# Performance work log

Measured on AMD Instinct MI355X. Metric: run time of the kernel, lower is better.

The kernel has to match this reference:

```python
"""Hybrid bidirectional encoder block (Hymba-style parallel head groups).

One trunk layer: macaron half-step SwiGLU FFN -> parallel head groups
[differential attention with rotary | bidirectional S5 diagonal SSM + GLU]
read from one combined input projection, concatenated into one output
projection -> macaron half-step SwiGLU FFN; final RMSNorm.
The same parameter arrays are applied to two request batches:
  x_prompt (BATCH, SEQ, D_MODEL)        -> y_prompt (BATCH, SEQ, D_MODEL)
  x_sample (DEC_BATCH, DEC_SEQ, D_MODEL) -> y_sample (DEC_BATCH, DEC_SEQ, D_MODEL)
"""
import math
import jax, jax.numpy as jnp
from jax import lax

D_MODEL = 1024
BATCH = 32
SEQ = 2048
DEPTH = 1
DEC_BATCH = 8
DEC_SEQ = 4096

ATT_HEADS = 4
ATT_QK_DIM = 64
ATT_V_DIM = 2 * ATT_QK_DIM
ATT_WIDTH = ATT_HEADS * ATT_V_DIM
QK_WIDTH = ATT_HEADS * ATT_QK_DIM
SSM_WIDTH = D_MODEL - ATT_WIDTH
SSM_GROUP = 16
SSM_GROUPS = SSM_WIDTH // SSM_GROUP
SSM_STATE = 64
MIX_WIDTH = ATT_WIDTH + SSM_WIDTH
IN_WIDTH = 4 * QK_WIDTH + ATT_WIDTH + SSM_WIDTH
D_FF = 2816
ROPE_THETA = 10000.0
Q_BLOCK = 128
NORM_EPS = 1e-6
SUBLN_EPS = 1e-5
DT_MIN = 1e-3
DT_MAX = 1e-1


def rms_norm(x, g, eps=NORM_EPS):
    xf = x.astype(jnp.float32)
    y = xf * lax.rsqrt(jnp.mean(xf * xf, axis=-1, keepdims=True) + eps)
    return (y * g.astype(jnp.float32)).astype(x.dtype)


def swiglu(x, w_gate, w_up, w_down):
    return (jax.nn.silu(x @ w_gate) * (x @ w_up)) @ w_down


def rope(x):
    L, d = x.shape[1], x.shape[-1]
    half = d // 2
    inv_freq = ROPE_THETA ** (-jnp.arange(half, dtype=jnp.float32) / half)
    ang = jnp.arange(L, dtype=jnp.float32)[:, None] * inv_freq[None, :]
    cos = jnp.cos(ang)[None, :, None, :]
    sin = jnp.sin(ang)[None, :, None, :]
    xf = x.astype(jnp.float32)
    x1, x2 = xf[..., :half], xf[..., half:]
    out = jnp.concatenate([x1 * cos - x2 * sin, x2 * cos + x1 * sin], axis=-1)
    return out.astype(x.dtype)


def diff_attention(q1, q2, k1, k2, v, lam, sub_g, lambda_init):
    B, L, H, d = q1.shape
    nb = L // Q_BLOCK
    scale = d ** -0.5

    def to_blocks(q):
        return (q * scale).reshape(B, nb, Q_BLOCK, H, d).transpose(1, 0, 2, 3, 4)

    def one_block(qs):
        qa, qb = qs
        s1 = jnp.einsum('bqhd,bkhd->bhqk', qa, k1).astype(jnp.float32)
        s2 = jnp.einsum('bqhd,bkhd->bhqk', qb, k2).astype(jnp.float32)
        p = jax.nn.softmax(s1, axis=-1) - lam * jax.nn.softmax(s2, axis=-1)
        return jnp.einsum('bhqk,bkhe->bqhe', p.astype(v.dtype), v)

    o = lax.map(one_block, (to_blocks(q1), to_blocks(q2)))
    o = o.transpose(1, 0, 2, 3, 4).reshape(B, L, H, 2 * d)
    o = rms_norm(o, sub_g, SUBLN_EPS) * (1.0 - lambda_init)
    return o.reshape(B, L, H * 2 * d)


def _ssm_combine(e1, e2):
    a1, b1 = e1
    a2, b2 = e2
    return a1 * a2, a2 * b1 + b2


def ssm_bidir(u, a_re, a_im, log_dt, b_re, b_im, c_re, c_im, d_skip):
    uf = u.astype(jnp.float32)
    uc = uf.astype(jnp.complex64)
    y = uf * d_skip.astype(jnp.float32)
    for direction, rev in enumerate((False, True)):
        lam = lax.complex(a_re[direction].astype(jnp.float32), a_im[direction].astype(jnp.float32))
        dt = jnp.exp(log_dt[direction].astype(jnp.float32))
        lam_bar = jnp.exp(lam * dt)
        b = lax.complex(b_re[direction].astype(jnp.float32), b_im[direction].astype(jnp.float32))
        b_bar = ((lam_bar - 1.0) / lam)[..., None] * b
        bu = jnp.einsum('blgh,gph->blgp', uc, b_bar)
        a = jnp.broadcast_to(lam_bar, bu.shape)
        _, h = lax.associative_scan(_ssm_combine, (a, bu), axis=1, reverse=rev)
        c = lax.complex(c_re[direction].astype(jnp.float32), c_im[direction].astype(jnp.float32))
        y = y + jnp.real(jnp.einsum('blgp,ghp->blgh', h, c))
    return y.astype(u.dtype)


def _trunk(x, ffn1_norm, ffn1_w_gate, ffn1_w_up, ffn1_w_down, mix_norm, w_in,
           lambda_q1, lambda_k1, lambda_q2, lambda_k2, attn_sub_norm,
           ssm_a_re, ssm_a_im, ssm_log_dt, ssm_b_re, ssm_b_im, ssm_c_re, ssm_c_im,
           ssm_d, ssm_w_glu, w_out, ffn2_norm, ffn2_w_gate, ffn2_w_up, ffn2_w_down,
           final_norm):
    B, L, _ = x.shape
    for l in range(DEPTH):
        h = rms_norm(x, ffn1_norm[l])
        x = x + 0.5 * swiglu(h, ffn1_w_gate[l], ffn1_w_up[l], ffn1_w_down[l])
        h = rms_norm(x, mix_norm[l])
        proj = h @ w_in[l]
        q1, q2, k1, k2, v, u = jnp.split(
            proj, [QK_WIDTH, 2 * QK_WIDTH, 3 * QK_WIDTH, 4 * QK_WIDTH, 4 * QK_WIDTH + ATT_WIDTH], axis=-1)
        heads = lambda t: t.reshape(B, L, ATT_HEADS, ATT_QK_DIM)
        q1, q2, k1, k2 = rope(heads(q1)), rope(heads(q2)), rope(heads(k1)), rope(heads(k2))
        v = v.reshape(B, L, ATT_HEADS, ATT_V_DIM)
        lambda_init = 0.8 - 0.6 * math.exp(-0.3 * l)
        lam = (jnp.exp(jnp.sum(lambda_q1[l].astype(jnp.float32) * lambda_k1[l].astype(jnp.float32)))
               - jnp.exp(jnp.sum(lambda_q2[l].astype(jnp.float32) * lambda_k2[l].astype(jnp.float32)))
               + lambda_init)
        attn_out = diff_attention(q1, q2, k1, k2, v, lam, attn_sub_norm[l], lambda_init)
        s = ssm_bidir(u.reshape(B, L, SSM_GROUPS, SSM_GROUP), ssm_a_re[l], ssm_a_im[l], ssm_log_dt[l],
                      ssm_b_re[l], ssm_b_im[l], ssm_c_re[l], ssm_c_im[l],
                      ssm_d[l].reshape(SSM_GROUPS, SSM_GROUP)).reshape(B, L, SSM_WIDTH)
        s = jax.nn.gelu(s)
        ssm_out = s * jax.nn.sigmoid(s @ ssm_w_glu[l])
        x = x + jnp.concatenate([attn_out, ssm_out], axis=-1) @ w_out[l]
        h = rms_norm(x, ffn2_norm[l])
        x = x + 0.5 * swiglu(h, ffn2_w_gate[l], ffn2_w_up[l], ffn2_w_down[l])
    return rms_norm(x, final_norm)


def setup_inputs(seed: int = 0) -> dict:
    key = jax.random.key(seed)
    ks = iter(jax.random.split(key, 40))
    f32 = jnp.float32

    def nrm(shape, std):
        return jax.random.normal(next(ks), shape, f32) * std

    def gain(shape):
        return 1.0 + nrm(shape, 0.02)

    G, P, H = SSM_GROUPS, SSM_STATE, SSM_GROUP
    n = jnp.arange(P, dtype=f32)
    a_re = -0.5 + nrm((DEPTH, 2, G, P), 0.01)
    a_im = jnp.pi * n + nrm((DEPTH, 2, G, P), 0.01)
    log_dt = jax.random.uniform(next(ks), (DEPTH, 2, G, P), f32,
                                math.log(DT_MIN), math.log(DT_MAX))
    return {
        "x_prompt": nrm((BATCH, SEQ, D_MODEL), 1.0),
        "x_sample": nrm((DEC_BATCH, DEC_SEQ, D_MODEL), 1.0),
        "ffn1_norm": gain((DEPTH, D_MODEL)),
        "ffn1_w_gate": nrm((DEPTH, D_MODEL, D_FF), D_MODEL ** -0.5),
        "ffn1_w_up": nrm((DEPTH, D_MODEL, D_FF), D_MODEL ** -0.5),
        "ffn1_w_down": nrm((DEPTH, D_FF, D_MODEL), D_FF ** -0.5),
        "mix_norm": gain((DEPTH, D_MODEL)),
        "w_in": nrm((DEPTH, D_MODEL, IN_WIDTH), D_MODEL ** -0.5),
        "lambda_q1": nrm((DEPTH, ATT_QK_DIM), 0.1),
        "lambda_k1": nrm((DEPTH, ATT_QK_DIM), 0.1),
        "lambda_q2": nrm((DEPTH, ATT_QK_DIM), 0.1),
        "lambda_k2": nrm((DEPTH, ATT_QK_DIM), 0.1),
        "attn_sub_norm": gain((DEPTH, ATT_V_DIM)),
        "ssm_a_re": a_re,
        "ssm_a_im": a_im,
        "ssm_log_dt": log_dt,
        "ssm_b_re": nrm((DEPTH, 2, G, P, H), (2 * H) ** -0.5),
        "ssm_b_im": nrm((DEPTH, 2, G, P, H), (2 * H) ** -0.5),
        "ssm_c_re": nrm((DEPTH, 2, G, H, P), (2 * P) ** -0.5),
        "ssm_c_im": nrm((DEPTH, 2, G, H, P), (2 * P) ** -0.5),
        "ssm_d": nrm((DEPTH, SSM_WIDTH), 1.0),
        "ssm_w_glu": nrm((DEPTH, SSM_WIDTH, SSM_WIDTH), SSM_WIDTH ** -0.5),
        "w_out": nrm((DEPTH, MIX_WIDTH, D_MODEL), MIX_WIDTH ** -0.5),
        "ffn2_norm": gain((DEPTH, D_MODEL)),
        "ffn2_w_gate": nrm((DEPTH, D_MODEL, D_FF), D_MODEL ** -0.5),
        "ffn2_w_up": nrm((DEPTH, D_MODEL, D_FF), D_MODEL ** -0.5),
        "ffn2_w_down": nrm((DEPTH, D_FF, D_MODEL), D_FF ** -0.5),
        "final_norm": gain((D_MODEL,)),
    }


def reference(x_prompt, x_sample, ffn1_norm, ffn1_w_gate, ffn1_w_up, ffn1_w_down, mix_norm, w_in,
              lambda_q1, lambda_k1, lambda_q2, lambda_k2, attn_sub_norm,
              ssm_a_re, ssm_a_im, ssm_log_dt, ssm_b_re, ssm_b_im, ssm_c_re, ssm_c_im,
              ssm_d, ssm_w_glu, w_out, ffn2_norm, ffn2_w_gate, ffn2_w_up, ffn2_w_down,
              final_norm):
    params = (ffn1_norm, ffn1_w_gate, ffn1_w_up, ffn1_w_down, mix_norm, w_in,
              lambda_q1, lambda_k1, lambda_q2, lambda_k2, attn_sub_norm,
              ssm_a_re, ssm_a_im, ssm_log_dt, ssm_b_re, ssm_b_im, ssm_c_re, ssm_c_im,
              ssm_d, ssm_w_glu, w_out, ffn2_norm, ffn2_w_gate, ffn2_w_up, ffn2_w_down,
              final_norm)
    y_prompt = _trunk(x_prompt, *params)
    y_sample = _trunk(x_sample, *params)
    return (y_prompt, y_sample)
```

## Files before the change

kernel.hip:

```cpp
#include <hip/hip_runtime.h>
#include <hip/hip_cooperative_groups.h>
#include <cstdio>
#include <cstdint>
namespace cg = cooperative_groups;

#ifndef MK_MULTI
#define MK_MULTI 0
#endif

#define LAS __attribute__((address_space(3)))
#define GAS __attribute__((address_space(1)))
typedef unsigned short bf16_t;
typedef short bf16x8 __attribute__((ext_vector_type(8)));
typedef short s16x4 __attribute__((ext_vector_type(4)));
typedef float f32x4 __attribute__((ext_vector_type(4)));
typedef float f32x2 __attribute__((ext_vector_type(2)));
typedef float f32x16 __attribute__((ext_vector_type(16)));
typedef unsigned u32x4 __attribute__((ext_vector_type(4)));
typedef unsigned u32x2 __attribute__((ext_vector_type(2)));

constexpr int DM = 1024, MP = 65536, MT = 98304, LPR = 2048, LSM = 4096, DFF = 2816;
constexpr int NCH = MT / 64;
constexpr int MG = 32 * NCH;
constexpr int LDU = 1280;
constexpr float C2 = 0.125f * 1.4426950408889634f;
constexpr float LOG2E = 1.4426950408889634f;

constexpr size_t MiB = (size_t)1 << 20;
constexpr size_t WS_XB = 0;
constexpr size_t WS_H = 192 * MiB;
constexpr size_t WS_Q12 = 192 * MiB;
constexpr size_t WS_K12 = 288 * MiB;
constexpr size_t WS_V = 384 * MiB;
constexpr size_t WS_UH = 480 * MiB;
constexpr size_t WS_S = 600 * MiB;
constexpr size_t WS_W1 = 720 * MiB, WS_W1D = 731 * MiB, WS_WIN = 737 * MiB, WS_WOUT = 741 * MiB, WS_WGLU = 743 * MiB, WS_W2 = 744 * MiB, WS_W2D = 755 * MiB;
constexpr size_t WS_SS = 761 * MiB;
constexpr size_t WS_ROPE = 767 * MiB;
constexpr size_t WS_BBAR = 768 * MiB;
constexpr size_t WS_SCAL = 769 * MiB;
constexpr size_t WS_END = 770 * MiB;
constexpr size_t DO_MIX = 0;
constexpr size_t DO_BTY = 192 * MiB;
constexpr size_t DO_WSM = 272 * MiB;
constexpr size_t DO_LPOW = 288 * MiB;
constexpr size_t DO_KK = 292 * MiB;

#define LDS_WAIT() asm volatile("s_waitcnt lgkmcnt(0)" ::: "memory")
#define VM_WAIT() asm volatile("s_waitcnt vmcnt(0)" ::: "memory")
#define MEMFENCE() asm volatile("" ::: "memory")

__device__ __forceinline__ int tidx() { int t = threadIdx.x; asm volatile("" : "+v"(t)); return t; }
__device__ __forceinline__ unsigned cvt_pk_bf16(float lo, float hi) { unsigned r; asm volatile("v_cvt_pk_bf16_f32 %0, %1, %2" : "=v"(r) : "v"(lo), "v"(hi)); return r; }
__device__ __forceinline__ float bf_lo(unsigned w) { return __uint_as_float(w << 16); }
__device__ __forceinline__ float bf_hi(unsigned w) { return __uint_as_float(w & 0xffff0000u); }
__device__ __forceinline__ float fast_rcp(float x) { return __builtin_amdgcn_rcpf(x); }
__device__ __forceinline__ float fast_exp2(float x) { return __builtin_amdgcn_exp2f(x); }
__device__ __forceinline__ float rinv_of(const float* ss, int row) {
    const f32x4* p = (const f32x4*)(ss + (size_t)row * 16);
    const f32x4 a = p[0], b = p[1], c = p[2], d = p[3];
    const float s = ((a.x + a.y) + (a.z + a.w)) + ((b.x + b.y) + (b.z + b.w)) + ((c.x + c.y) + (c.z + c.w)) + ((d.x + d.y) + (d.z + d.w));
    return rsqrtf(s * (1.0f / 1024.0f) + 1e-6f);
}

namespace pg8 {
constexpr int BM = 256, BK = 64, HALF = 128, HTB = HALF * BK * 2, STAGE_BYTES = 8 * HTB, NXCD = 8, WGM = 8;
__host__ __device__ __forceinline__ int lds_byte(int r, int c) { const int st = (r >> 4) * 2 + (c >> 5), rr = r & 15, cc = c & 31, ob = rr * 64 + cc * 2; return st * 1024 + (ob ^ (((ob >> 9) & 1) << 5)); }
__host__ __device__ __forceinline__ void stage_rc(int b, int& R, int& C) { const int st = b / 1024, sb = b % 1024, swz = sb ^ (((sb >> 9) & 1) << 5); R = (st >> 1) * 16 + swz / 64; C = (st & 1) * 32 + (swz % 64) / 2; }
__host__ __device__ __forceinline__ int perm32(int rho) { const int n = rho >> 4, i = rho & 15; return 8 * (i >> 2) + 4 * n + (i & 3); }
struct Unit { int pm, pn; };
struct Gemm { const bf16_t* A; const bf16_t* Bt; int M, N, K, lda, ldb, gdiv, gtiles; };
struct StaticOrder {
    int nM, nN, nwg, G, c;
    __device__ void init(int M, int N, int G_, int c_) { nM = M / BM; nN = N / BM; nwg = nM * nN; G = G_; c = c_; }
    __device__ bool next(int i, Unit& u) const {
        const long L = (long)i * G + c; if (L >= nwg) return false;
        int wgid = (int)L; { const int q = nwg / NXCD, r = nwg % NXCD, xcd = wgid % NXCD, off = wgid / NXCD; wgid = (xcd < r ? xcd * (q + 1) : r * (q + 1) + (xcd - r) * q) + off; }
        const int nig = WGM * nN, gid = wgid / nig, fm = gid * WGM, gsz = (nM - fm) < WGM ? (nM - fm) : WGM;
        u.pm = fm + ((wgid % nig) % gsz); u.pn = (wgid % nig) / gsz; return true;
    }
};
template <class Epi>
__device__ __forceinline__ void gemm_phase(LAS unsigned char* lds, const Gemm g, const StaticOrder& S, const Epi& E) {
    const int tid = tidx(), wid = __builtin_amdgcn_readfirstlane(tid >> 6), lane = tid & 63, wr = wid >> 2, wc = wid & 3, fr = lane & 15, fq = lane >> 4;
    const int K = g.K, nt = K / BK;
    unsigned voffA[2], voffB[2];
#pragma unroll
    for (int i = 0; i < 2; ++i) { int R, C; stage_rc(tid * 16 + i * 8192, R, C); const int Rb = (R & ~31) + perm32(R & 31);
        voffA[i] = (unsigned)(R * g.lda + C) * 2u; voffB[i] = (unsigned)(Rb * g.ldb + C) * 2u; }
    const size_t kstep = (size_t)(BK * 2);
    const size_t hstepA = (size_t)HALF * g.lda * 2, hstepB = (size_t)HALF * g.ldb * 2;
    const size_t tstepA = 2 * hstepA, tstepB = 2 * hstepB;
    const unsigned ldsw = (unsigned)wid * 1024u;
    const int aoff = lds_byte(wr * 64 + fr, fq * 8), boff = lds_byte(wc * 32 + fr, fq * 8);
#define PG8_BT(u) ((u).pn + (g.gdiv ? ((u).pm / g.gdiv) * g.gtiles : 0))
#define PG8_SA(b, h) (((b) * 2 + (h)) * HTB)
// ... 48 lines not shown
        if (!has_next) break;
#pragma unroll
        for (int a = 0; a < 2; ++a)
#pragma unroll
            for (int b = 0; b < 2; ++b)
#pragma unroll
                for (int m = 0; m < 4; ++m)
#pragma unroll
                    for (int n = 0; n < 2; ++n) acc[a][b][m][n] = (f32x4){0.f, 0.f, 0.f, 0.f};
        cur = nxt; cA = nA; cB = nB; ++ui;
        if (wr == 1) PG8_BAR;
    }
    PG8_WAIT_V(0);
    PG8_BAR;
#undef PG8_BT
#undef PG8_SA
#undef PG8_SB
#undef PG8_STAGE
#undef PG8_LDA
#undef PG8_LDB
#undef PG8_MMA
#undef PG8_WAIT_V
#undef PG8_WAIT_L
#undef PG8_BAR
#undef PG8_SCHED
}

typedef f32x4 Acc[2][2][4][2];

struct EpiSwiGLU {
    bf16_t* H; const float* ss;
    __device__ __forceinline__ void operator()(const Acc& acc, const Unit& u, int wr, int wc, int fr, int fq) const {
        const int row0 = u.pm * BM + wr * 64 + fr, col0 = u.pn * 128 + wc * 32 + 8 * fq;
#pragma unroll
        for (int ai = 0; ai < 2; ++ai)
#pragma unroll
            for (int m = 0; m < 4; ++m) {
                const int row = row0 + ai * HALF + m * 16; const float ri = rinv_of(ss, row);
                float hv[8];
#pragma unroll
                for (int n = 0; n < 2; ++n)
#pragma unroll
                    for (int j = 0; j < 4; ++j) { const float gt = acc[ai][0][m][n][j] * ri, up = acc[ai][1][m][n][j] * ri;
                        hv[n * 4 + j] = gt * up * fast_rcp(1.0f + fast_exp2(-gt * LOG2E)); }
                u32x4 w; w.x = cvt_pk_bf16(hv[0], hv[1]); w.y = cvt_pk_bf16(hv[2], hv[3]); w.z = cvt_pk_bf16(hv[4], hv[5]); w.w = cvt_pk_bf16(hv[6], hv[7]);
                *(u32x4*)(H + (size_t)row * DFF + col0) = w;
                if (m & 1) MEMFENCE();
            }
    }
};
struct EpiRes {
    const float* baseP; const float* baseS; const bf16_t* base16; float alpha; float* out32; bf16_t* out16; float* ss;
    __device__ __forceinline__ void operator()(const Acc& acc, const Unit& u, int wr, int wc, int fr, int fq) const {
        const int row0 = u.pm * BM + wr * 64 + fr;
#pragma unroll
        for (int ai = 0; ai < 2; ++ai)
#pragma unroll
            for (int m = 0; m < 4; ++m) {
                const int row = row0 + ai * HALF + m * 16; float sq = 0.f;
#pragma unroll
                for (int bj = 0; bj < 2; ++bj) {
                    const int col = u.pn * BM + bj * HALF + wc * 32 + 8 * fq; const size_t off = (size_t)row * DM + col;
                    f32x4 b0, b1;
                    if (base16) { const u32x4 w = *(const u32x4*)(base16 + off); b0 = (f32x4){bf_lo(w.x), bf_hi(w.x), bf_lo(w.y), bf_hi(w.y)}; b1 = (f32x4){bf_lo(w.z), bf_hi(w.z), bf_lo(w.w), bf_hi(w.w)}; }
                    else { const GAS float* bp = (u.pm < MP / BM) ? (const GAS float*)baseP + off : (const GAS float*)baseS + (off - (size_t)MP * DM); b0 = *(const GAS f32x4*)bp; b1 = *(const GAS f32x4*)(bp + 4); }
                    const f32x4 v0 = b0 + acc[ai][bj][m][0] * alpha, v1 = b1 + acc[ai][bj][m][1] * alpha;
                    sq += (v0.x * v0.x + v0.y * v0.y) + (v0.z * v0.z + v0.w * v0.w) + (v1.x * v1.x + v1.y * v1.y) + (v1.z * v1.z + v1.w * v1.w);
                    if (out32) { *(f32x4*)(out32 + off) = v0; *(f32x4*)(out32 + off + 4) = v1; }
                    if (out16) { u32x4 w; w.x = cvt_pk_bf16(v0.x, v0.y); w.y = cvt_pk_bf16(v0.z, v0.w); w.z = cvt_pk_bf16(v1.x, v1.y); w.w = cvt_pk_bf16(v1.z, v1.w); *(u32x4*)(out16 + off) = w; }
                }
                if (ss) { sq += __shfl_xor(sq, 16); sq += __shfl_xor(sq, 32); if (fq == 0) ss[(size_t)row * 16 + u.pn * 4 + wc] = sq; }
                if (m & 1) MEMFENCE();
            }
    }
};
struct EpiProj {
    const float* ss; const f32x4* rope; bf16_t *Q12, *K12, *V, *UH;
    __device__ __forceinline__ void operator()(const Acc& acc, const Unit& u, int wr, int wc, int fr, int fq) const {
        const int row0 = u.pm * BM + wr * 64 + fr; const int pn = u.pn;
#pragma unroll
        for (int ai = 0; ai < 2; ++ai)
#pragma unroll
            for (int m = 0; m < 4; ++m) {
                const int row = row0 + ai * HALF + m * 16; const float ri = rinv_of(ss, row);
                if (pn < 4) {
                    const int pos = row < MP ? (row & (LPR - 1)) : ((row - MP) & (LSM - 1));
                    const f32x4* rp = rope + ((size_t)pos * 32 + 8 * fq) / 2;
                    const float sc = (pn < 2 ? C2 : 1.0f) * ri;
                    float o1[8], o2[8];
#pragma unroll
                    for (int q = 0; q < 4; ++q) { const f32x4 cs = rp[q];
                        { const int e = 2 * q; const float x1 = acc[ai][0][m][e >> 2][e & 3] * sc, x2 = acc[ai][1][m][e >> 2][e & 3] * sc; o1[e] = x1 * cs.x - x2 * cs.y; o2[e] = x2 * cs.x + x1 * cs.y; }
                        { const int e = 2 * q + 1; const float x1 = acc[ai][0][m][e >> 2][e & 3] * sc, x2 = acc[ai][1][m][e >> 2][e & 3] * sc; o1[e] = x1 * cs.z - x2 * cs.w; o2[e] = x2 * cs.z + x1 * cs.w; } }
                    bf16_t* dst = (pn < 2 ? Q12 : K12) + (size_t)row * 512 + (pn & 1) * 256 + wc * 64 + 8 * fq;
                    u32x4 w; w.x = cvt_pk_bf16(o1[0], o1[1]); w.y = cvt_pk_bf16(o1[2], o1[3]); w.z = cvt_pk_bf16(o1[4], o1[5]); w.w = cvt_pk_bf16(o1[6], o1[7]); *(u32x4*)dst = w;
                    w.x = cvt_pk_bf16(o2[0], o2[1]); w.y = cvt_pk_bf16(o2[2], o2[3]); w.z = cvt_pk_bf16(o2[4], o2[5]); w.w = cvt_pk_bf16(o2[6], o2[7]); *(u32x4*)(dst + 32) = w;
                } else {
#pragma unroll
                    for (int bj = 0; bj < 2; ++bj) {
                        const f32x4 v0 = acc[ai][bj][m][0] * ri, v1 = acc[ai][bj][m][1] * ri;
                        u32x4 w; w.x = cvt_pk_bf16(v0.x, v0.y); w.y = cvt_pk_bf16(v0.z, v0.w); w.z = cvt_pk_bf16(v1.x, v1.y); w.w = cvt_pk_bf16(v1.z, v1.w);
                        const int c0 = (pn & 1) * 256 + bj * HALF + wc * 32 + 8 * fq;
                        if (pn < 6) *(u32x4*)(V + (size_t)row * 512 + c0) = w;
                        else { const int gq = c0 >> 4, hi0 = c0 & 15; *(u32x4*)(UH + ((size_t)gq * NCH + (row >> 6)) * LDU + (row & 63) * 16 + hi0) = w; }
                    }
                }
                if (m & 1) MEMFENCE();
            }
    }
};
struct EpiS {
    float* S;
    __device__ __forceinline__ void operator()(const Acc& acc, const Unit& u, int wr, int wc, int fr, int fq) const {
        const int row0 = u.pm * BM + wr * 64 + fr;
#pragma unroll
        for (int ai = 0; ai < 2; ++ai)
#pragma unroll
            for (int m = 0; m < 4; ++m) { const int row = row0 + ai * HALF + m * 16;
#pragma unroll
                for (int bj = 0; bj < 2; ++bj) { float* p = S + (size_t)row * 256 + bj * HALF + wc * 32 + 8 * fq; *(f32x4*)p = acc[ai][bj][m][0]; *(f32x4*)(p + 4) = acc[ai][bj][m][1]; } }
    }
};
struct EpiY {
    bf16_t* SG;
    __device__ __forceinline__ void operator()(const Acc& acc, const Unit& u, int wr, int wc, int fr, int fq) const {
        const int row0 = u.pm * BM + wr * 64 + fr;
#pragma unroll
        for (int ai = 0; ai < 2; ++ai)
#pragma unroll
            for (int m = 0; m < 4; ++m) { const int row = row0 + ai * HALF + m * 16; const int gq = row / NCH, ch = row - gq * NCH;
#pragma unroll
                for (int bj = 0; bj < 2; ++bj) {
                    const int c0 = u.pn * BM + bj * HALF + wc * 32 + 8 * fq, j = c0 >> 4, ho0 = c0 & 15;
                    float hv[8];
#pragma unroll
                    for (int e = 0; e < 8; ++e) { const float y = acc[ai][bj][m][e >> 2][e & 3]; const float z = 1.5957691216057308f * (y + 0.044715f * y * y * y);
                        hv[e] = y * fast_rcp(1.0f + fast_exp2(-z * LOG2E)); }
                    u32x4 w; w.x = cvt_pk_bf16(hv[0], hv[1]); w.y = cvt_pk_bf16(hv[2], hv[3]); w.z = cvt_pk_bf16(hv[4], hv[5]); w.w = cvt_pk_bf16(hv[6], hv[7]);
                    *(u32x4*)(SG + ((size_t)ch * 64 + j) * 512 + gq * 16 + ho0) = w;
                } }
    }
};
struct EpiGLU {
    const bf16_t* SG; bf16_t* MIX;
    __device__ __forceinline__ void operator()(const Acc& acc, const Unit& u, int wr, int wc, int fr, int fq) const {
        const int row0 = u.pm * BM + wr * 64 + fr;
#pragma unroll
        for (int ai = 0; ai < 2; ++ai)
#pragma unroll
            for (int m = 0; m < 4; ++m) { const int row = row0 + ai * HALF + m * 16;
#pragma unroll
                for (int bj = 0; bj < 2; ++bj) {
                    const int c0 = u.pn * BM + bj * HALF + wc * 32 + 8 * fq;
                    const u32x4 sw = *(const u32x4*)(SG + (size_t)row * 512 + c0);
                    const float sv[8] = {bf_lo(sw.x), bf_hi(sw.x), bf_lo(sw.y), bf_hi(sw.y), bf_lo(sw.z), bf_hi(sw.z), bf_lo(sw.w), bf_hi(sw.w)};
                    float hv[8];
#pragma unroll
                    for (int e = 0; e < 8; ++e) hv[e] = sv[e] * fast_rcp(1.0f + fast_exp2(-acc[ai][bj][m][e >> 2][e & 3] * LOG2E));
                    u32x4 w; w.x = cvt_pk_bf16(hv[0], hv[1]); w.y = cvt_pk_bf16(hv[2], hv[3]); w.z = cvt_pk_bf16(hv[4], hv[5]); w.w = cvt_pk_bf16(hv[6], hv[7]);
                    *(u32x4*)(MIX + (size_t)row * DM + 512 + c0) = w;
                }
                if (m & 1) MEMFENCE(); }
    }
};
}

namespace att {
constexpr int NW = 8, QBLK = 32, KVBLK = 64;
constexpr int SHM_V = KVBLK * 128 * 2, SHM_K = KVBLK * 64 * 2;
constexpr int OFF_V = 0, OFF_K = 2 * SHM_V, OFF_WS = OFF_K + 2 * SHM_K, OFF_ST = OFF_WS + NW * 64 * 4, LDS_BYTES = OFF_ST + 65536;
constexpr float THR = 8.f;
#define KSWZ(row, colB) ((row) * 128 + ((colB) ^ ((((row) >> 1) & 7) << 4)))
#define SBAR() __builtin_amdgcn_sched_barrier(0)
__device__ __forceinline__ int crow(int r, int hi) { return (r & 3) + 8 * (r >> 2) + 4 * hi; }
__device__ __forceinline__ void partialSM(f32x16& p0, f32x16& p1, float& m_reg, float& alpha) {
    float pmax = p0[0];
#pragma unroll
    for (int r = 1; r < 16; ++r) pmax = fmaxf(pmax, p0[r]);
#pragma unroll
    for (int r = 0; r < 16; ++r) pmax = fmaxf(pmax, p1[r]);
    { auto rr = __builtin_amdgcn_permlane32_swap(__float_as_uint(pmax), __float_as_uint(pmax), false, false); pmax = fmaxf(__uint_as_float(rr[0]), __uint_as_float(rr[1])); }
    float mn;
    if (__builtin_expect(__all(pmax - m_reg <= THR), 1)) { mn = m_reg; alpha = 1.f; }
    else { mn = fmaxf(m_reg, pmax); alpha = fast_exp2(m_reg - mn); m_reg = mn; }
#pragma unroll
    for (int r = 0; r < 16; ++r) p0[r] -= mn;
#pragma unroll
    for (int r = 0; r < 16; ++r) p1[r] -= mn;
#pragma unroll
    for (int r = 0; r < 16; ++r) p0[r] = fast_exp2(p0[r]);
}
__device__ __forceinline__ void finishSM(f32x16& p0, f32x16& p1, float alpha, float& l_reg, bf16x8& pa0, bf16x8& pa1, bf16x8& pa2, bf16x8& pa3) {
#pragma unroll
    for (int r = 0; r < 16; ++r) p1[r] = fast_exp2(p1[r]);
    float ps = 0;
// ... 229 lines not shown
            const float tr = cr * L.x - ci * L.y, ti = cr * L.y + ci * L.x; const f32x2* bb = BBAR + (size_t)(s0 + p) * 16;
#pragma unroll
            for (int e = 0; e < 16; ++e) { const f32x2 b = bb[e]; accv[e] += tr * b.x - ti * b.y; } }
        if (dir == 0 && k == 0) accv[ho] += a.in[I_SSMD][gq * 16 + ho];
        float* dst = KK + (((size_t)(gq * 2 + dir) * 64 + k) * 16 + ho) * 16;
#pragma unroll
        for (int e = 0; e < 16; e += 4) *(f32x4*)(dst + e) = (f32x4){accv[e], accv[e + 1], accv[e + 2], accv[e + 3]}; }
    bf16_t* WSM = (bf16_t*)(dob + DO_WSM);
    for (int i = gt; i < 32 * 256 * 64 * 2; i += GN) { const int half = i & 1, ii = (i >> 1) & 63, n = (i >> 7) & 255, gq = i >> 15; const int dir = n >> 7, ri = (n >> 6) & 1, p = n & 63;
        const int s = (gq * 2 + dir) * 64 + p; const f32x2 L = LPOW[(size_t)s * 65 + (dir ? ii : 63 - ii)]; const f32x2* bb = BBAR + (size_t)s * 16 + half * 8;
        float v[8];
#pragma unroll
        for (int e = 0; e < 8; ++e) { const f32x2 b = bb[e]; v[e] = ri ? (L.x * b.y + L.y * b.x) : (L.x * b.x - L.y * b.y); }
        u32x4 w; w.x = pk2(v[0], v[1]); w.y = pk2(v[2], v[3]); w.z = pk2(v[4], v[5]); w.w = pk2(v[6], v[7]);
        *(u32x4*)(WSM + ((size_t)(gq * 256 + n)) * 1024 + ii * 16 + half * 8) = w; }
    bf16_t* BTY = (bf16_t*)(dob + DO_BTY);
    for (int i = gt; i < 32 * 1024 * 32; i += GN) { const int pb = i & 7, ri = (i >> 3) & 1, dir = (i >> 4) & 1, n = (i >> 5) & 1023, gq = i >> 15; const int j = n >> 4, ho = n & 15;
        const int s0 = (gq * 2 + dir) * 64 + pb * 8; const size_t cb = ((size_t)(dir * 32 + gq) * 16 + ho) * 64 + pb * 8; const int e = dir ? 64 - j : j + 1;
        float v[8];
#pragma unroll
        for (int q = 0; q < 8; ++q) { const f32x2 L = LPOW[(size_t)(s0 + q) * 65 + e]; const float cr = cre[cb + q], ci = cim[cb + q]; v[q] = ri ? -(cr * L.y + ci * L.x) : (cr * L.x - ci * L.y); }
        u32x4 w; w.x = pk2(v[0], v[1]); w.y = pk2(v[2], v[3]); w.z = pk2(v[4], v[5]); w.w = pk2(v[6], v[7]);
        *(u32x4*)(BTY + ((size_t)(gq * 1024 + n)) * LDU + 1024 + dir * 128 + ri * 64 + pb * 8) = w; }
    bf16_t* XB = (bf16_t*)(ws + WS_XB); float* SS = (float*)(ws + WS_SS);
    for (int m = gw; m < MT; m += NGW) {
        const float* xrow = m < MP ? a.in[I_XP] + (size_t)m * DM : a.in[I_XS] + (size_t)(m - MP) * DM;
        const f32x4* xr = (const f32x4*)xrow + lane; f32x4 v[4]; float s = 0.f;
#pragma unroll
        for (int j = 0; j < 4; ++j) { v[j] = xr[64 * j]; s += (v[j].x * v[j].x + v[j].y * v[j].y) + (v[j].z * v[j].z + v[j].w * v[j].w); }
        s = wave_sum(s);
        u32x2* o8 = (u32x2*)(XB + (size_t)m * DM) + lane;
#pragma unroll
        for (int j = 0; j < 4; ++j) o8[64 * j] = (u32x2){pk2(v[j].x, v[j].y), pk2(v[j].z, v[j].w)};
        if (lane < 16) SS[(size_t)m * 16 + lane] = lane == 0 ? s : 0.f;
    }
}
__device__ __forceinline__ void phase_toeplitz(unsigned char* dob) {
    const int gt = blockIdx.x * NTHR + tidx(), GN = gridDim.x * NTHR;
    const float* KK = (const float*)(dob + DO_KK); bf16_t* BTY = (bf16_t*)(dob + DO_BTY);
    for (int it = gt; it < 32 * 1024 * 128; it += GN) { const int half = it & 1, i = (it >> 1) & 63, n = (it >> 7) & 1023, gq = it >> 17; const int j = n >> 4, ho = n & 15;
        f32x4 v0 = {0.f, 0.f, 0.f, 0.f}, v1 = v0;
        if (j >= i) { const float* s = KK + (((size_t)(gq * 2 + 0) * 64 + (j - i)) * 16 + ho) * 16 + half * 8; v0 += *(const f32x4*)s; v1 += *(const f32x4*)(s + 4); }
        if (i >= j) { const float* s = KK + (((size_t)(gq * 2 + 1) * 64 + (i - j)) * 16 + ho) * 16 + half * 8; v0 += *(const f32x4*)s; v1 += *(const f32x4*)(s + 4); }
        u32x4 w; w.x = pk2(v0.x, v0.y); w.y = pk2(v0.z, v0.w); w.z = pk2(v1.x, v1.y); w.w = pk2(v1.z, v1.w);
        *(u32x4*)(BTY + ((size_t)(gq * 1024 + n)) * LDU + i * 16 + half * 8) = w; }
}
__device__ __forceinline__ void phase_chunkscan(unsigned char* ws, unsigned char* dob) {
    const int gt = blockIdx.x * NTHR + tidx(), GN = gridDim.x * NTHR;
    const f32x2* LPOW = (const f32x2*)(dob + DO_LPOW); const float* S = (const float*)(ws + WS_S); bf16_t* UH = (bf16_t*)(ws + WS_UH);
    for (int it = gt; it < 32 * 40 * 128; it += GN) { const int p = it & 63, dir = (it >> 6) & 1, rest = it >> 7, bt = rest % 40, gq = rest / 40;
        const int c0 = bt < 32 ? bt * 32 : 1024 + (bt - 32) * 64, nc = bt < 32 ? 32 : 64;
        const f32x2 L = LPOW[(size_t)((gq * 2 + dir) * 64 + p) * 65 + 64];
        float hr = 0.f, hi_ = 0.f;
        for (int cc = 0; cc < nc; ++cc) { const int c = dir ? nc - 1 - cc : cc; const size_t row = (size_t)gq * NCH + c0 + c;
            bf16_t* d = UH + row * LDU + 1024 + dir * 128 + p; d[0] = (bf16_t)f2bf(hr); d[64] = (bf16_t)f2bf(hi_);
            const float sr = S[row * 256 + dir * 128 + p], si = S[row * 256 + dir * 128 + 64 + p];
            const float nr = L.x * hr - L.y * hi_ + sr, ni = L.x * hi_ + L.y * hr + si; hr = nr; hi_ = ni; } }
}
__device__ __forceinline__ void phase_attn(const Args& a, unsigned char* ws, unsigned char* dob, char* lds) {
    const float lam = ((const float*)(ws + WS_SCAL))[0];
    const bf16_t* Q12 = (const bf16_t*)(ws + WS_Q12); const bf16_t* K12 = (const bf16_t*)(ws + WS_K12); const bf16_t* V = (const bf16_t*)(ws + WS_V); bf16_t* MIX = (bf16_t*)(dob + DO_MIX);
    for (int u = blockIdx.x; u < 1536; u += gridDim.x) {
        long row0; int seq, h, q0;
        if (u < 512) { const int i = u >> 8, cc = u & 255, x = cc & 7, j = cc >> 3; const int bh = (i * 8 + x) * 2 + (j >> 4), qb = j & 15; row0 = MP + (long)(bh >> 2) * LSM; seq = LSM; h = bh & 3; q0 = qb * 256; }
        else { const int v = u - 512, i = v >> 8, cc = v & 255, x = cc & 7, j = cc >> 3; const int bh = (i * 8 + x) * 4 + (j >> 3), qb = j & 7; row0 = (long)(bh >> 2) * LPR; seq = LPR; h = bh & 3; q0 = qb * 256; }
        att::attn_unit(Q12, K12, V, MIX, a.in[I_SUBN], lam, row0, seq, h, q0, lds);
    }
}
__device__ __forceinline__ void phase_final(const Args& a) {
    const int tid = tidx(), lane = tid & 63, gw = blockIdx.x * 8 + (tid >> 6), NGW = gridDim.x * 8;
    const f32x4* gp = (const f32x4*)a.in[I_FN] + lane; f32x4 gv[4];
#pragma unroll
    for (int j = 0; j < 4; ++j) gv[j] = gp[64 * j];
    for (int m = gw; m < MT; m += NGW) { f32x4* xr = (f32x4*)(a.out + (size_t)m * DM) + lane; f32x4 v[4]; float s = 0.f;
#pragma unroll
        for (int j = 0; j < 4; ++j) { v[j] = xr[64 * j]; s += (v[j].x * v[j].x + v[j].y * v[j].y) + (v[j].z * v[j].z + v[j].w * v[j].w); }
        const float ri = rsqrtf(wave_sum(s) * (1.0f / 1024.0f) + 1e-6f);
#pragma unroll
        for (int j = 0; j < 4; ++j) xr[64 * j] = v[j] * ri * gv[j]; }
}

__global__ void __launch_bounds__(NTHR, 2) fwd_kernel(Args a) {
    extern __shared__ __attribute__((aligned(16))) unsigned char lds[];
    LAS unsigned char* L3 = (LAS unsigned char*)lds;
    unsigned char* ws = a.ws; unsigned char* dob = (unsigned char*)a.out;
    const int G = gridDim.x, lo = a.ph_lo, hi = a.ph_hi;
#ifndef ONLY_PHASE
#define ONLY_PHASE -1
#endif
#define IN(k) ((ONLY_PHASE < 0 || ONLY_PHASE == (k)) && lo <= (k) && (k) < hi)
#if MK_MULTI
#define SEAM(k) do { } while (0)
#else
#define SEAM(k) do { if (IN(k) && IN((k) + 1)) { cg::this_grid().sync(); } } while (0)
#endif
    bf16_t* XB = (bf16_t*)(ws + WS_XB); bf16_t* H = (bf16_t*)(ws + WS_H); float* SS = (float*)(ws + WS_SS);
    pg8::StaticOrder S;
    if (IN(0)) { phase_tables(a, ws, dob); } SEAM(0);
    if (IN(1)) { phase_prep(a, ws, dob, L3); __syncthreads(); } SEAM(1);
    if (IN(2)) {
        phase_toeplitz(dob);
        pg8::Gemm g{XB, (const bf16_t*)(ws + WS_W1), MT, 2 * DFF, 1024, 1024, 1024, 0, 0}; S.init(MT, 2 * DFF, G, (int)blockIdx.x);
        pg8::EpiSwiGLU E{H, SS}; pg8::gemm_phase(L3, g, S, E);
    } SEAM(2);
    if (IN(3)) {
        pg8::Gemm g{H, (const bf16_t*)(ws + WS_W1D), MT, 1024, DFF, DFF, DFF, 0, 0}; S.init(MT, 1024, G, (int)blockIdx.x);
        pg8::EpiRes E{a.in[I_XP], a.in[I_XS], nullptr, 0.5f, nullptr, XB, SS}; pg8::gemm_phase(L3, g, S, E);
    } SEAM(3);
    if (IN(4)) {
        pg8::Gemm g{XB, (const bf16_t*)(ws + WS_WIN), MT, 2048, 1024, 1024, 1024, 0, 0}; S.init(MT, 2048, G, (int)blockIdx.x);
        pg8::EpiProj E{SS, (const f32x4*)(ws + WS_ROPE), (bf16_t*)(ws + WS_Q12), (bf16_t*)(ws + WS_K12), (bf16_t*)(ws + WS_V), (bf16_t*)(ws + WS_UH)}; pg8::gemm_phase(L3, g, S, E);
    } SEAM(4);
    if (IN(5)) {
        pg8::Gemm g{(const bf16_t*)(ws + WS_UH), (const bf16_t*)(dob + DO_WSM), MG, 256, 1024, LDU, 1024, 6, 1}; S.init(MG, 256, G, (int)blockIdx.x);
        pg8::EpiS E{(float*)(ws + WS_S)}; pg8::gemm_phase(L3, g, S, E);
    } SEAM(5);
    if (IN(6)) { phase_chunkscan(ws, dob); phase_attn(a, ws, dob, (char*)lds); } SEAM(6);
    if (IN(7)) {
        pg8::Gemm g{(const bf16_t*)(ws + WS_UH), (const bf16_t*)(dob + DO_BTY), MG, 1024, LDU, LDU, LDU, 6, 4}; S.init(MG, 1024, G, (int)blockIdx.x);
        pg8::EpiY E{(bf16_t*)(ws + WS_Q12)}; pg8::gemm_phase(L3, g, S, E);
    } SEAM(7);
    if (IN(8)) {
        pg8::Gemm g{(const bf16_t*)(ws + WS_Q12), (const bf16_t*)(ws + WS_WGLU), MT, 512, 512, 512, 512, 0, 0}; S.init(MT, 512, G, (int)blockIdx.x);
        pg8::EpiGLU E{(const bf16_t*)(ws + WS_Q12), (bf16_t*)(dob + DO_MIX)}; pg8::gemm_phase(L3, g, S, E);
    } SEAM(8);
    if (IN(9)) {
        pg8::Gemm g{(const bf16_t*)(dob + DO_MIX), (const bf16_t*)(ws + WS_WOUT), MT, 1024, 1024, 1024, 1024, 0, 0}; S.init(MT, 1024, G, (int)blockIdx.x);
        pg8::EpiRes E{nullptr, nullptr, XB, 1.0f, nullptr, XB, SS}; pg8::gemm_phase(L3, g, S, E);
    } SEAM(9);
    if (IN(10)) {
        pg8::Gemm g{XB, (const bf16_t*)(ws + WS_W2), MT, 2 * DFF, 1024, 1024, 1024, 0, 0}; S.init(MT, 2 * DFF, G, (int)blockIdx.x);
        pg8::EpiSwiGLU E{H, SS}; pg8::gemm_phase(L3, g, S, E);
    } SEAM(10);
    if (IN(11)) {
        pg8::Gemm g{H, (const bf16_t*)(ws + WS_W2D), MT, 1024, DFF, DFF, DFF, 0, 0}; S.init(MT, 1024, G, (int)blockIdx.x);
        pg8::EpiRes E{nullptr, nullptr, XB, 0.5f, a.out, nullptr, nullptr}; pg8::gemm_phase(L3, g, S, E);
    } SEAM(11);
    if (IN(12)) { phase_final(a); }
#undef IN
#undef SEAM
}

extern "C" void kernel_launch(void* const* d_in, const int* in_sizes, int n_in, void* d_out, int out_size, void* d_ws, size_t ws_size, hipStream_t stream) {
    static int grid = 0;
    if (grid == 0) {
        if (n_in != 28 || in_sizes[0] != MP * DM || out_size != MT * DM || ws_size < WS_END) { fprintf(stderr, "kernel_launch: unexpected shapes n_in %d in0 %d out %d ws %zu\n", n_in, n_in > 0 ? in_sizes[0] : -1, out_size, ws_size); grid = -1; return; }
        int dev = 0, cus = 0, per_cu = 0;
        hipGetDevice(&dev); hipDeviceGetAttribute(&cus, hipDeviceAttributeMultiprocessorCount, dev);
        if (hipFuncSetAttribute((const void*)fwd_kernel, hipFuncAttributeMaxDynamicSharedMemorySize, LDS_BYTES) != hipSuccess) { fprintf(stderr, "kernel_launch: hipFuncSetAttribute failed\n"); grid = -1; return; }
        if (hipOccupancyMaxActiveBlocksPerMultiprocessor(&per_cu, (const void*)fwd_kernel, NTHR, LDS_BYTES) != hipSuccess || per_cu < 1) { fprintf(stderr, "kernel_launch: occupancy query says %d\n", per_cu); per_cu = 1; }
        (void)hipGetLastError();
        grid = cus * 1;
    }
    if (grid < 0) return;
    Args a{};
    for (int i = 0; i < 28; ++i) a.in[i] = (const float*)d_in[i];
    a.out = (float*)d_out; a.ws = (unsigned char*)d_ws;
#if MK_MULTI
    for (int p = 0; p < NPHASE; ++p) { a.ph_lo = p; a.ph_hi = p + 1; hipLaunchKernelGGL(fwd_kernel, dim3(grid), dim3(NTHR), LDS_BYTES, stream, a); }
#else
    a.ph_lo = 0; a.ph_hi = NPHASE;
    void* args[] = {&a};
    hipError_t e = hipLaunchCooperativeKernel((const void*)fwd_kernel, dim3(grid), dim3(NTHR), args, LDS_BYTES, stream);
    if (e != hipSuccess) fprintf(stderr, "kernel_launch: cooperative launch failed: %s (grid %d)\n", hipGetErrorString(e), grid);
#endif
}
```

Before: 5.900 ms.

## Accumulate row sum-of-squares atomically and prefetch epilogue loads in batches

Row RMS statistics are now accumulated with relaxed atomic adds into one float per row, with a separate buffer per norm stage. This replaces the 16 partial slots per row that each reader had to sum. The epilogues (residual, projection, GLU, SwiGLU) issue all their base, rope and gate loads up front before the math, and use fewer compiler fences, so memory latency can overlap with compute. The residual epilogue is templated on the bf16-versus-fp32 base type so the runtime branch is gone. A PROBE_PHASE macro that repeats a chosen phase for timing is also added; it is off by default. Atomics add contention and make the summation order nondeterministic, and holding prefetched values raises register pressure.

```diff
diff --git a/kernel.hip b/kernel.hip
--- a/kernel.hip
+++ b/kernel.hip
@@ -8,6 +8,9 @@
 #define MK_MULTI 0
 #endif
 
+#ifndef PROBE_PHASE
+#define PROBE_PHASE -1
+#endif
 #define LAS __attribute__((address_space(3)))
 #define GAS __attribute__((address_space(1)))
 typedef unsigned short bf16_t;
@@ -56,12 +59,7 @@
 __device__ __forceinline__ float bf_hi(unsigned w) { return __uint_as_float(w & 0xffff0000u); }
 __device__ __forceinline__ float fast_rcp(float x) { return __builtin_amdgcn_rcpf(x); }
 __device__ __forceinline__ float fast_exp2(float x) { return __builtin_amdgcn_exp2f(x); }
-__device__ __forceinline__ float rinv_of(const float* ss, int row) {
-    const f32x4* p = (const f32x4*)(ss + (size_t)row * 16);
-    const f32x4 a = p[0], b = p[1], c = p[2], d = p[3];
-    const float s = ((a.x + a.y) + (a.z + a.w)) + ((b.x + b.y) + (b.z + b.w)) + ((c.x + c.y) + (c.z + c.w)) + ((d.x + d.y) + (d.z + d.w));
-    return rsqrtf(s * (1.0f / 1024.0f) + 1e-6f);
-}
+__device__ __forceinline__ float rinv_of(const float* ss, int row) { return rsqrtf(ss[row] * (1.0f / 1024.0f) + 1e-6f); }
 
 namespace pg8 {
 constexpr int BM = 256, BK = 64, HALF = 128, HTB = HALF * BK * 2, STAGE_BYTES = 8 * HTB, NXCD = 8, WGM = 8;
@@ -176,11 +174,16 @@
     bf16_t* H; const float* ss;
     __device__ __forceinline__ void operator()(const Acc& acc, const Unit& u, int wr, int wc, int fr, int fq) const {
         const int row0 = u.pm * BM + wr * 64 + fr, col0 = u.pn * 128 + wc * 32 + 8 * fq;
+        float rv[2][4];
 #pragma unroll
         for (int ai = 0; ai < 2; ++ai)
 #pragma unroll
+            for (int m = 0; m < 4; ++m) rv[ai][m] = ss[row0 + ai * HALF + m * 16];
+#pragma unroll
+        for (int ai = 0; ai < 2; ++ai)
+#pragma unroll
             for (int m = 0; m < 4; ++m) {
-                const int row = row0 + ai * HALF + m * 16; const float ri = rinv_of(ss, row);
+                const int row = row0 + ai * HALF + m * 16; const float ri = rsqrtf(rv[ai][m] * (1.0f / 1024.0f) + 1e-6f);
                 float hv[8];
 #pragma unroll
                 for (int n = 0; n < 2; ++n)
@@ -189,51 +192,71 @@
                         hv[n * 4 + j] = gt * up * fast_rcp(1.0f + fast_exp2(-gt * LOG2E)); }
                 u32x4 w; w.x = cvt_pk_bf16(hv[0], hv[1]); w.y = cvt_pk_bf16(hv[2], hv[3]); w.z = cvt_pk_bf16(hv[4], hv[5]); w.w = cvt_pk_bf16(hv[6], hv[7]);
                 *(u32x4*)(H + (size_t)row * DFF + col0) = w;
-                if (m & 1) MEMFENCE();
             }
     }
 };
-struct EpiRes {
+template <bool B16> struct EpiRes {
     const float* baseP; const float* baseS; const bf16_t* base16; float alpha; float* out32; bf16_t* out16; float* ss;
     __device__ __forceinline__ void operator()(const Acc& acc, const Unit& u, int wr, int wc, int fr, int fq) const {
         const int row0 = u.pm * BM + wr * 64 + fr;
-#pragma unroll
-        for (int ai = 0; ai < 2; ++ai)
+        const GAS float* b32 = (u.pm < MP / BM) ? (const GAS float*)baseP : (const GAS float*)baseS - (size_t)MP * DM;
+#pragma unroll
+        for (int ai = 0; ai < 2; ++ai) {
+            u32x4 p16[4][2]; f32x4 p32[4][2][2];
+#pragma unroll
+            for (int m = 0; m < 4; ++m)
+#pragma unroll
+                for (int bj = 0; bj < 2; ++bj) { const size_t off = (size_t)(row0 + ai * HALF + m * 16) * DM + u.pn * BM + bj * HALF + wc * 32 + 8 * fq;
+                    if (B16) p16[m][bj] = *(const u32x4*)(base16 + off); else { p32[m][bj][0] = *(const GAS f32x4*)(b32 + off); p32[m][bj][1] = *(const GAS f32x4*)(b32 + off + 4); } }
 #pragma unroll
             for (int m = 0; m < 4; ++m) {
                 const int row = row0 + ai * HALF + m * 16; float sq = 0.f;
 #pragma unroll
                 for (int bj = 0; bj < 2; ++bj) {
-                    const int col = u.pn * BM + bj * HALF + wc * 32 + 8 * fq; const size_t off = (size_t)row * DM + col;
+                    const size_t off = (size_t)row * DM + u.pn * BM + bj * HALF + wc * 32 + 8 * fq;
                     f32x4 b0, b1;
-                    if (base16) { const u32x4 w = *(const u32x4*)(base16 + off); b0 = (f32x4){bf_lo(w.x), bf_hi(w.x), bf_lo(w.y), bf_hi(w.y)}; b1 = (f32x4){bf_lo(w.z), bf_hi(w.z), bf_lo(w.w), bf_hi(w.w)}; }
-                    else { const GAS float* bp = (u.pm < MP / BM) ? (const GAS float*)baseP + off : (const GAS float*)baseS + (off - (size_t)MP * DM); b0 = *(const GAS f32x4*)bp; b1 = *(const GAS f32x4*)(bp + 4); }
+                    if (B16) { const u32x4 w = p16[m][bj]; b0 = (f32x4){bf_lo(w.x), bf_hi(w.x), bf_lo(w.y), bf_hi(w.y)}; b1 = (f32x4){bf_lo(w.z), bf_hi(w.z), bf_lo(w.w), bf_hi(w.w)}; }
+                    else { b0 = p32[m][bj][0]; b1 = p32[m][bj][1]; }
                     const f32x4 v0 = b0 + acc[ai][bj][m][0] * alpha, v1 = b1 + acc[ai][bj][m][1] * alpha;
                     sq += (v0.x * v0.x + v0.y * v0.y) + (v0.z * v0.z + v0.w * v0.w) + (v1.x * v1.x + v1.y * v1.y) + (v1.z * v1.z + v1.w * v1.w);
                     if (out32) { *(f32x4*)(out32 + off) = v0; *(f32x4*)(out32 + off + 4) = v1; }
                     if (out16) { u32x4 w; w.x = cvt_pk_bf16(v0.x, v0.y); w.y = cvt_pk_bf16(v0.z, v0.w); w.z = cvt_pk_bf16(v1.x, v1.y); w.w = cvt_pk_bf16(v1.z, v1.w); *(u32x4*)(out16 + off) = w; }
                 }
-                if (ss) { sq += __shfl_xor(sq, 16); sq += __shfl_xor(sq, 32); if (fq == 0) ss[(size_t)row * 16 + u.pn * 4 + wc] = sq; }
-                if (m & 1) MEMFENCE();
+                if (ss) { sq += __shfl_xor(sq, 16); sq += __shfl_xor(sq, 32); if (fq == 0) __hip_atomic_fetch_add(ss + row, sq, __ATOMIC_RELAXED, __HIP_MEMORY_SCOPE_AGENT); }
             }
+            MEMFENCE();
+        }
     }
 };
 struct EpiProj {
     const float* ss; const f32x4* rope; bf16_t *Q12, *K12, *V, *UH;
     __device__ __forceinline__ void operator()(const Acc& acc, const Unit& u, int wr, int wc, int fr, int fq) const {
         const int row0 = u.pm * BM + wr * 64 + fr; const int pn = u.pn;
+        float rv[2][4];
 #pragma unroll
         for (int ai = 0; ai < 2; ++ai)
 #pragma unroll
-            for (int m = 0; m < 4; ++m) {
-                const int row = row0 + ai * HALF + m * 16; const float ri = rinv_of(ss, row);
+            for (int m = 0; m < 4; ++m) rv[ai][m] = ss[row0 + ai * HALF + m * 16];
+#pragma unroll
+        for (int am = 0; am < 4; ++am) {
+            const int ai = am >> 1;
+            f32x4 rp[2][4];
+            if (pn < 4) {
+#pragma unroll
+                for (int mm = 0; mm < 2; ++mm) { const int m = (am & 1) * 2 + mm; const int row = row0 + ai * HALF + m * 16; const int pos = row < MP ? (row & (LPR - 1)) : ((row - MP) & (LSM - 1));
+                    const f32x4* p = rope + (size_t)pos * 16 + 4 * fq;
+#pragma unroll
+                    for (int q = 0; q < 4; ++q) rp[mm][q] = p[q]; }
+            }
+#pragma unroll
+            for (int mm = 0; mm < 2; ++mm) {
+                const int m = (am & 1) * 2 + mm;
+                const int row = row0 + ai * HALF + m * 16; const float ri = rsqrtf(rv[ai][m] * (1.0f / 1024.0f) + 1e-6f);
                 if (pn < 4) {
-                    const int pos = row < MP ? (row & (LPR - 1)) : ((row - MP) & (LSM - 1));
-                    const f32x4* rp = rope + ((size_t)pos * 32 + 8 * fq) / 2;
                     const float sc = (pn < 2 ? C2 : 1.0f) * ri;
                     float o1[8], o2[8];
 #pragma unroll
-                    for (int q = 0; q < 4; ++q) { const f32x4 cs = rp[q];
+                    for (int q = 0; q < 4; ++q) { const f32x4 cs = rp[mm][q];
                         { const int e = 2 * q; const float x1 = acc[ai][0][m][e >> 2][e & 3] * sc, x2 = acc[ai][1][m][e >> 2][e & 3] * sc; o1[e] = x1 * cs.x - x2 * cs.y; o2[e] = x2 * cs.x + x1 * cs.y; }
                         { const int e = 2 * q + 1; const float x1 = acc[ai][0][m][e >> 2][e & 3] * sc, x2 = acc[ai][1][m][e >> 2][e & 3] * sc; o1[e] = x1 * cs.z - x2 * cs.w; o2[e] = x2 * cs.z + x1 * cs.w; } }
                     bf16_t* dst = (pn < 2 ? Q12 : K12) + (size_t)row * 512 + (pn & 1) * 256 + wc * 64 + 8 * fq;
@@ -249,8 +272,9 @@
                         else { const int gq = c0 >> 4, hi0 = c0 & 15; *(u32x4*)(UH + ((size_t)gq * NCH + (row >> 6)) * LDU + (row & 63) * 16 + hi0) = w; }
                     }
                 }
-                if (m & 1) MEMFENCE();
             }
+            MEMFENCE();
+        }
     }
 };
 struct EpiS {
@@ -290,21 +314,27 @@
     __device__ __forceinline__ void operator()(const Acc& acc, const Unit& u, int wr, int wc, int fr, int fq) const {
         const int row0 = u.pm * BM + wr * 64 + fr;
 #pragma unroll
-        for (int ai = 0; ai < 2; ++ai)
+        for (int ai = 0; ai < 2; ++ai) {
+            u32x4 pre[4][2];
+#pragma unroll
+            for (int m = 0; m < 4; ++m)
+#pragma unroll
+                for (int bj = 0; bj < 2; ++bj) pre[m][bj] = *(const u32x4*)(SG + (size_t)(row0 + ai * HALF + m * 16) * 512 + u.pn * BM + bj * HALF + wc * 32 + 8 * fq);
 #pragma unroll
             for (int m = 0; m < 4; ++m) { const int row = row0 + ai * HALF + m * 16;
 #pragma unroll
                 for (int bj = 0; bj < 2; ++bj) {
                     const int c0 = u.pn * BM + bj * HALF + wc * 32 + 8 * fq;
-                    const u32x4 sw = *(const u32x4*)(SG + (size_t)row * 512 + c0);
+                    const u32x4 sw = pre[m][bj];
                     const float sv[8] = {bf_lo(sw.x), bf_hi(sw.x), bf_lo(sw.y), bf_hi(sw.y), bf_lo(sw.z), bf_hi(sw.z), bf_lo(sw.w), bf_hi(sw.w)};
                     float hv[8];
 #pragma unroll
                     for (int e = 0; e < 8; ++e) hv[e] = sv[e] * fast_rcp(1.0f + fast_exp2(-acc[ai][bj][m][e >> 2][e & 3] * LOG2E));
                     u32x4 w; w.x = cvt_pk_bf16(hv[0], hv[1]); w.y = cvt_pk_bf16(hv[2], hv[3]); w.z = cvt_pk_bf16(hv[4], hv[5]); w.w = cvt_pk_bf16(hv[6], hv[7]);
                     *(u32x4*)(MIX + (size_t)row * DM + 512 + c0) = w;
-                }
-                if (m & 1) MEMFENCE(); }
+                } }
+            MEMFENCE();
+        }
     }
 };
 }
@@ -600,7 +630,8 @@
         u32x2* o8 = (u32x2*)(XB + (size_t)m * DM) + lane;
 #pragma unroll
         for (int j = 0; j < 4; ++j) o8[64 * j] = (u32x2){pk2(v[j].x, v[j].y), pk2(v[j].z, v[j].w)};
-        if (lane < 16) SS[(size_t)m * 16 + lane] = lane == 0 ? s : 0.f;
+        if (lane < 2) SS[(size_t)(lane + 1) * MT + m] = 0.f;
+        if (lane == 0) SS[m] = s;
     }
 }
 __device__ __forceinline__ void phase_toeplitz(unsigned char* dob) {
@@ -664,45 +695,47 @@
 #endif
     bf16_t* XB = (bf16_t*)(ws + WS_XB); bf16_t* H = (bf16_t*)(ws + WS_H); float* SS = (float*)(ws + WS_SS);
     pg8::StaticOrder S;
-    if (IN(0)) { phase_tables(a, ws, dob); } SEAM(0);
-    if (IN(1)) { phase_prep(a, ws, dob, L3); __syncthreads(); } SEAM(1);
-    if (IN(2)) {
+#define REPS(k) for (int rep_ = 0; rep_ < ((PROBE_PHASE == (k)) ? 2 : 1); ++rep_)
+#define RSYNC() do { if (rep_) cg::this_grid().sync(); } while (0)
+    if (IN(0)) REPS(0) { RSYNC(); phase_tables(a, ws, dob); } SEAM(0);
+    if (IN(1)) REPS(1) { RSYNC(); phase_prep(a, ws, dob, L3); __syncthreads(); } SEAM(1);
+    if (IN(2)) REPS(2) { RSYNC();
         phase_toeplitz(dob);
         pg8::Gemm g{XB, (const bf16_t*)(ws + WS_W1), MT, 2 * DFF, 1024, 1024, 1024, 0, 0}; S.init(MT, 2 * DFF, G, (int)blockIdx.x);
         pg8::EpiSwiGLU E{H, SS}; pg8::gemm_phase(L3, g, S, E);
     } SEAM(2);
-    if (IN(3)) {
+    if (IN(3)) REPS(3) { RSYNC();
         pg8::Gemm g{H, (const bf16_t*)(ws + WS_W1D), MT, 1024, DFF, DFF, DFF, 0, 0}; S.init(MT, 1024, G, (int)blockIdx.x);
-        pg8::EpiRes E{a.in[I_XP], a.in[I_XS], nullptr, 0.5f, nullptr, XB, SS}; pg8::gemm_phase(L3, g, S, E);
+        pg8::EpiRes<false> E{a.in[I_XP], a.in[I_XS], nullptr, 0.5f, nullptr, XB, SS + MT}; pg8::gemm_phase(L3, g, S, E);
     } SEAM(3);
-    if (IN(4)) {
+    if (IN(4)) REPS(4) { RSYNC();
         pg8::Gemm g{XB, (const bf16_t*)(ws + WS_WIN), MT, 2048, 1024, 1024, 1024, 0, 0}; S.init(MT, 2048, G, (int)blockIdx.x);
-        pg8::EpiProj E{SS, (const f32x4*)(ws + WS_ROPE), (bf16_t*)(ws + WS_Q12), (bf16_t*)(ws + WS_K12), (bf16_t*)(ws + WS_V), (bf16_t*)(ws + WS_UH)}; pg8::gemm_phase(L3, g, S, E);
+        pg8::EpiProj E{SS + MT, (const f32x4*)(ws + WS_ROPE), (bf16_t*)(ws + WS_Q12), (bf16_t*)(ws + WS_K12), (bf16_t*)(ws + WS_V), (bf16_t*)(ws + WS_UH)}; pg8::gemm_phase(L3, g, S, E);
     } SEAM(4);
-    if (IN(5)) {
+    if (IN(5)) REPS(5) { RSYNC();
         pg8::Gemm g{(const bf16_t*)(ws + WS_UH), (const bf16_t*)(dob + DO_WSM), MG, 256, 1024, LDU, 1024, 6, 1}; S.init(MG, 256, G, (int)blockIdx.x);
         pg8::EpiS E{(float*)(ws + WS_S)}; pg8::gemm_phase(L3, g, S, E);
     } SEAM(5);
-    if (IN(6)) { phase_chunkscan(ws, dob); phase_attn(a, ws, dob, (char*)lds); } SEAM(6);
-    if (IN(7)) {
+    if (IN(6)) REPS(6) { RSYNC(); phase_chunkscan(ws, dob); phase_attn(a, ws, dob, (char*)lds); } SEAM(6);
+    if (IN(7)) REPS(7) { RSYNC();
         pg8::Gemm g{(const bf16_t*)(ws + WS_UH), (const bf16_t*)(dob + DO_BTY), MG, 1024, LDU, LDU, LDU, 6, 4}; S.init(MG, 1024, G, (int)blockIdx.x);
         pg8::EpiY E{(bf16_t*)(ws + WS_Q12)}; pg8::gemm_phase(L3, g, S, E);
     } SEAM(7);
-    if (IN(8)) {
+    if (IN(8)) REPS(8) { RSYNC();
         pg8::Gemm g{(const bf16_t*)(ws + WS_Q12), (const bf16_t*)(ws + WS_WGLU), MT, 512, 512, 512, 512, 0, 0}; S.init(MT, 512, G, (int)blockIdx.x);
         pg8::EpiGLU E{(const bf16_t*)(ws + WS_Q12), (bf16_t*)(dob + DO_MIX)}; pg8::gemm_phase(L3, g, S, E);
     } SEAM(8);
-    if (IN(9)) {
+    if (IN(9)) REPS(9) { RSYNC();
         pg8::Gemm g{(const bf16_t*)(dob + DO_MIX), (const bf16_t*)(ws + WS_WOUT), MT, 1024, 1024, 1024, 1024, 0, 0}; S.init(MT, 1024, G, (int)blockIdx.x);
-        pg8::EpiRes E{nullptr, nullptr, XB, 1.0f, nullptr, XB, SS}; pg8::gemm_phase(L3, g, S, E);
+        pg8::EpiRes<true> E{nullptr, nullptr, XB, 1.0f, nullptr, XB, SS + 2 * MT}; pg8::gemm_phase(L3, g, S, E);
     } SEAM(9);
-    if (IN(10)) {
+    if (IN(10)) REPS(10) { RSYNC();
         pg8::Gemm g{XB, (const bf16_t*)(ws + WS_W2), MT, 2 * DFF, 1024, 1024, 1024, 0, 0}; S.init(MT, 2 * DFF, G, (int)blockIdx.x);
-        pg8::EpiSwiGLU E{H, SS}; pg8::gemm_phase(L3, g, S, E);
+        pg8::EpiSwiGLU E{H, SS + 2 * MT}; pg8::gemm_phase(L3, g, S, E);
     } SEAM(10);
-    if (IN(11)) {
+    if (IN(11)) REPS(11) { RSYNC();
         pg8::Gemm g{H, (const bf16_t*)(ws + WS_W2D), MT, 1024, DFF, DFF, DFF, 0, 0}; S.init(MT, 1024, G, (int)blockIdx.x);
-        pg8::EpiRes E{nullptr, nullptr, XB, 0.5f, a.out, nullptr, nullptr}; pg8::gemm_phase(L3, g, S, E);
+        pg8::EpiRes<true> E{nullptr, nullptr, XB, 0.5f, a.out, nullptr, nullptr}; pg8::gemm_phase(L3, g, S, E);
     } SEAM(11);
     if (IN(12)) { phase_final(a); }
 #undef IN
```

After: 5.704 ms. 3.3% less time.
